# Kernel tuning notes

Measured on AMD Instinct MI355X. Metric: run time of the kernel, lower is better.

The kernel has to match this reference:

```python
import jax, jax.numpy as jnp
from jax import lax
import numpy as np

D_MODEL = 1024
BATCH = 32
SEQ = 256
DEPTH = 2
DEC_BATCH = 8
DEC_SEQ = 4096
PAST_LEN = 512

GRID_W = 64
D_A = 512
CONV_A = 31
D_B = 512
CONV_B = 3
N_HEADS = 8
HEAD_DIM = 64
D_C = N_HEADS * HEAD_DIM
WIN_ROWS = 8
WIN_COLS = 16
Q_BLOCK_COLS = 16
K_BLOCK_COLS = 32
N_COL_BLOCKS = GRID_W // Q_BLOCK_COLS
D_FF = 2816
N_MOD = 9
N_IN = 2 * D_A + 3 * D_B + 3 * D_C + 3 * D_MODEL
CTX_Q_BLOCK = 128
EPS = 1e-6
NEG_INF = -1e30


def _rms(x, g):
    xf = x.astype(jnp.float32)
    y = xf * lax.rsqrt(jnp.mean(jnp.square(xf), axis=-1, keepdims=True) + EPS)
    return (y * g.astype(jnp.float32)).astype(x.dtype)


def _layer_norm(x, g, b):
    xf = x.astype(jnp.float32)
    mu = jnp.mean(xf, axis=-1, keepdims=True)
    xc = xf - mu
    y = xc * lax.rsqrt(jnp.mean(jnp.square(xc), axis=-1, keepdims=True) + EPS)
    return (y * g.astype(jnp.float32) + b.astype(jnp.float32)).astype(x.dtype)


def _swiglu(u, w_gate, w_up, w_down):
    return (jax.nn.silu(u @ w_gate) * (u @ w_up)) @ w_down


def _modulation(cvec, w_ada, b_ada):
    m = (jax.nn.silu(cvec) @ w_ada + b_ada).reshape(cvec.shape[0], N_MOD, D_MODEL)
    return [m[:, i][:, None, :] for i in range(N_MOD)]


def _dwconv(x, w, b=None):
    k = w.shape[0]
    y = lax.conv_general_dilated(
        x, w[:, None, :].astype(x.dtype), window_strides=(1,),
        padding=[(k // 2, k // 2)], dimension_numbers=('NWC', 'WIO', 'NWC'),
        feature_group_count=x.shape[-1])
    return y if b is None else y + b


def _project(u, w_in):
    sizes = [D_A, D_A, D_B, D_B, D_B, D_C, D_C, D_C, D_MODEL, D_MODEL]
    idx = [int(i) for i in np.cumsum(sizes)]
    return jnp.split(u @ w_in, idx, axis=-1)


def _heads(t):
    return t.reshape(*t.shape[:-1], N_HEADS, HEAD_DIM)


def _context_attention(q, k, v):
    b, t = q.shape[:2]
    scale = HEAD_DIM ** -0.5
    qb = q.reshape(b, t // CTX_Q_BLOCK, CTX_Q_BLOCK, N_HEADS, HEAD_DIM).transpose(1, 0, 2, 3, 4)

    def block(qi):
        s = jnp.einsum('bqhd,bkhd->bhqk', qi, k).astype(jnp.float32) * scale
        p = jax.nn.softmax(s, axis=-1).astype(v.dtype)
        return jnp.einsum('bhqk,bkhd->bqhd', p, v)

    o = lax.map(block, qb)
    return o.transpose(1, 0, 2, 3, 4).reshape(b, t, D_C)


def _neighbourhood_attention(q, k, v, k_ctx, v_ctx, rpb):
    b, t = q.shape[:2]
    rows = t // GRID_W
    kr = min(WIN_ROWS, rows)
    n_loc = kr * K_BLOCK_COLS
    scale = HEAD_DIM ** -0.5
    qg = q.reshape(b, rows, N_COL_BLOCKS, Q_BLOCK_COLS, N_HEADS, HEAD_DIM)
    kg = k.reshape(b, rows, GRID_W, N_HEADS, HEAD_DIM)
    vg = v.reshape(b, rows, GRID_W, N_HEADS, HEAD_DIM)
    q_cols = np.arange(GRID_W).reshape(N_COL_BLOCKS, Q_BLOCK_COLS)
    win_start = np.clip(q_cols - WIN_COLS // 2, 0, GRID_W - WIN_COLS)
    blk_start = np.clip(np.arange(N_COL_BLOCKS) * Q_BLOCK_COLS - WIN_COLS // 2, 0, GRID_W - K_BLOCK_COLS)
    k_cols = blk_start[:, None] + np.arange(K_BLOCK_COLS)
    kc = k_cols[:, None, :]
    col_valid = (kc >= win_start[..., None]) & (kc < win_start[..., None] + WIN_COLS)
    mask = jnp.asarray(np.broadcast_to(col_valid[:, :, None, :],
                                       (N_COL_BLOCKS, Q_BLOCK_COLS, kr, K_BLOCK_COLS))
                       .reshape(N_COL_BLOCKS, Q_BLOCK_COLS, n_loc))
    dc = np.clip(kc - q_cols[..., None], -(WIN_COLS - 1), WIN_COLS - 1) + WIN_COLS - 1
    col_bias = rpb[:, :, dc]

    def row(r):
        rs = jnp.clip(r - kr // 2, 0, rows - kr)
        k_rows = lax.dynamic_slice_in_dim(kg, rs, kr, axis=1)
        v_rows = lax.dynamic_slice_in_dim(vg, rs, kr, axis=1)
        k_loc = jnp.take(k_rows, k_cols, axis=2).transpose(0, 2, 1, 3, 4, 5).reshape(
            b, N_COL_BLOCKS, n_loc, N_HEADS, HEAD_DIM)
        v_loc = jnp.take(v_rows, k_cols, axis=2).transpose(0, 2, 1, 3, 4, 5).reshape(
            b, N_COL_BLOCKS, n_loc, N_HEADS, HEAD_DIM)
        dr = rs + jnp.arange(kr) - r + WIN_ROWS - 1
        bias = jnp.take(col_bias, dr, axis=1).transpose(0, 2, 3, 1, 4).reshape(
            N_HEADS, N_COL_BLOCKS, Q_BLOCK_COLS, n_loc)
        qr = lax.dynamic_index_in_dim(qg, r, axis=1, keepdims=False)
        s_loc = jnp.einsum('bjqhd,bjkhd->bhjqk', qr, k_loc).astype(jnp.float32) * scale \
            + bias.astype(jnp.float32)
        s_loc = jnp.where(mask, s_loc, NEG_INF)
        s_ctx = jnp.einsum('bjqhd,bphd->bhjqp', qr, k_ctx).astype(jnp.float32) * scale
        p = jax.nn.softmax(jnp.concatenate([s_loc, s_ctx], axis=-1), axis=-1).astype(v.dtype)
        o = jnp.einsum('bhjqk,bjkhd->bjqhd', p[..., :n_loc], v_loc) \
            + jnp.einsum('bhjqp,bphd->bjqhd', p[..., n_loc:], v_ctx)
        return o.reshape(b, GRID_W, N_HEADS, HEAD_DIM)

    o = lax.map(row, jnp.arange(rows))
    return o.transpose(1, 0, 2, 3, 4).reshape(b, t, D_C)


def _layer(x, mods, p, ctx_kv):
    sh1, sc1, g1, sh2, sc2, g2, sh3, sc3, g3 = mods
    u = _rms(x, p['g_ff1']) * (1 + sc1) + sh1
    x = x + 0.5 * g1 * _swiglu(u, p['w_ff1_gate'], p['w_ff1_up'], p['w_ff1_down'])

    u = _rms(x, p['g_mix']) * (1 + sc2) + sh2
    a_val, a_gate, b_g, c_g, h_b, q, k, v, ga, gb, gc = _project(u, p['w_in'])
    ha = _dwconv(a_val * jax.nn.sigmoid(a_gate), p['conv_a_w'], p['conv_a_b'])
    ya = jax.nn.silu(_layer_norm(ha, p['ln_a_g'], p['ln_a_b'])) @ p['w_a_out']
    yb = (b_g * _dwconv(c_g * h_b, p['conv_b_w'])) @ p['w_b_out']
    q = _rms(_heads(q), p['q_norm_g'])
    k = _rms(_heads(k), p['k_norm_g'])
    v = _heads(v)
    if ctx_kv is None:
        o = _context_attention(q, k, v)
        new_kv = (k, v)
    else:
        o = _neighbourhood_attention(q, k, v, ctx_kv[0], ctx_kv[1], p['rpb'])
        new_kv = None
    yc = o @ p['w_c_out']
    m = jax.nn.sigmoid(ga) * ya + jax.nn.sigmoid(gb) * yb + jax.nn.sigmoid(gc) * yc
    x = x + g2 * (m @ p['w_merge'])

    u = _rms(x, p['g_ff2']) * (1 + sc3) + sh3
    x = x + 0.5 * g3 * _swiglu(u, p['w_ff2_gate'], p['w_ff2_up'], p['w_ff2_down'])
    return x, new_kv


def setup_inputs(seed: int = 0) -> dict:
    key = jax.random.key(seed)
    ks = jax.random.split(key, 32)
    f32 = jnp.float32

    def nrm(k, shape, scale):
        return jax.random.normal(k, shape, f32) * scale

    L, D = DEPTH, D_MODEL
    return {
        "x_prompt": nrm(ks[0], (BATCH, SEQ, D), 1.0),
        "x_sample": nrm(ks[1], (DEC_BATCH, DEC_SEQ, D), 1.0),
        "cache_k": nrm(ks[2], (DEC_BATCH, DEPTH, PAST_LEN, N_HEADS, HEAD_DIM), 1.0),
        "cache_v": nrm(ks[3], (DEC_BATCH, DEPTH, PAST_LEN, N_HEADS, HEAD_DIM), 1.0),
        "c": nrm(ks[4], (DEC_BATCH, D), 1.0),
        "c_ctx": nrm(ks[5], (D,), 1.0),
        "w_ada": nrm(ks[6], (L, D, N_MOD * D), 0.5 * D ** -0.5),
        "b_ada": nrm(ks[7], (L, N_MOD * D), 0.02),
        "g_ff1": 1.0 + nrm(ks[8], (L, D), 0.02),
        "w_ff1_gate": nrm(ks[9], (L, D, D_FF), D ** -0.5),
        "w_ff1_up": nrm(ks[10], (L, D, D_FF), D ** -0.5),
        "w_ff1_down": nrm(ks[11], (L, D_FF, D), D_FF ** -0.5),
        "g_mix": 1.0 + nrm(ks[12], (L, D), 0.02),
        "w_in": nrm(ks[13], (L, D, N_IN), D ** -0.5),
        "conv_a_w": nrm(ks[14], (L, CONV_A, D_A), CONV_A ** -0.5),
        "conv_a_b": nrm(ks[15], (L, D_A), 0.02),
        "ln_a_g": 1.0 + nrm(ks[16], (L, D_A), 0.02),
        "ln_a_b": nrm(ks[17], (L, D_A), 0.02),
        "w_a_out": nrm(ks[18], (L, D_A, D), D_A ** -0.5),
        "conv_b_w": nrm(ks[19], (L, CONV_B, D_B), CONV_B ** -0.5),
        "w_b_out": nrm(ks[20], (L, D_B, D), D_B ** -0.5),
        "q_norm_g": 1.0 + nrm(ks[21], (L, HEAD_DIM), 0.02),
        "k_norm_g": 1.0 + nrm(ks[22], (L, HEAD_DIM), 0.02),
        "rpb": nrm(ks[23], (L, N_HEADS, 2 * WIN_ROWS - 1, 2 * WIN_COLS - 1), 0.1),
        "w_c_out": nrm(ks[24], (L, D_C, D), D_C ** -0.5),
        "w_merge": nrm(ks[25], (L, D, D), D ** -0.5),
        "g_ff2": 1.0 + nrm(ks[26], (L, D), 0.02),
        "w_ff2_gate": nrm(ks[27], (L, D, D_FF), D ** -0.5),
        "w_ff2_up": nrm(ks[28], (L, D, D_FF), D ** -0.5),
        "w_ff2_down": nrm(ks[29], (L, D_FF, D), D_FF ** -0.5),
    }


def reference(x_prompt, x_sample, cache_k, cache_v, c, c_ctx, w_ada, b_ada,
              g_ff1, w_ff1_gate, w_ff1_up, w_ff1_down, g_mix, w_in,
              conv_a_w, conv_a_b, ln_a_g, ln_a_b, w_a_out, conv_b_w, w_b_out,
              q_norm_g, k_norm_g, rpb, w_c_out, w_merge,
              g_ff2, w_ff2_gate, w_ff2_up, w_ff2_down):
    h_ctx = x_prompt
    h_lat = x_sample
    new_ks = []
    new_vs = []
    for l in range(DEPTH):
        p = {
            'g_ff1': g_ff1[l], 'w_ff1_gate': w_ff1_gate[l], 'w_ff1_up': w_ff1_up[l],
            'w_ff1_down': w_ff1_down[l], 'g_mix': g_mix[l], 'w_in': w_in[l],
            'conv_a_w': conv_a_w[l], 'conv_a_b': conv_a_b[l], 'ln_a_g': ln_a_g[l],
            'ln_a_b': ln_a_b[l], 'w_a_out': w_a_out[l], 'conv_b_w': conv_b_w[l],
            'w_b_out': w_b_out[l], 'q_norm_g': q_norm_g[l], 'k_norm_g': k_norm_g[l],
            'rpb': rpb[l], 'w_c_out': w_c_out[l], 'w_merge': w_merge[l],
            'g_ff2': g_ff2[l], 'w_ff2_gate': w_ff2_gate[l], 'w_ff2_up': w_ff2_up[l],
            'w_ff2_down': w_ff2_down[l],
        }
        mods_ctx = _modulation(c_ctx[None, :], w_ada[l], b_ada[l])
        mods_lat = _modulation(c, w_ada[l], b_ada[l])
        h_ctx, kv = _layer(h_ctx, mods_ctx, p, None)
        new_ks.append(kv[0])
        new_vs.append(kv[1])
        h_lat, _ = _layer(h_lat, mods_lat, p, (cache_k[:, l], cache_v[:, l]))
    new_k = jnp.stack(new_ks, axis=1)
    new_v = jnp.stack(new_vs, axis=1)
    return (h_ctx, h_lat, new_k, new_v)
```

## Files before the change

kernel.hip:

```cpp
#include <hip/hip_runtime.h>
#include <hip/hip_cooperative_groups.h>
#include <cstdio>
#include <cstdint>
namespace cg = cooperative_groups;

#define LAS __attribute__((address_space(3)))
typedef unsigned short bf16_t;
typedef short bf16x8 __attribute__((ext_vector_type(8)));
typedef short s16x4 __attribute__((ext_vector_type(4)));
typedef float f32x4 __attribute__((ext_vector_type(4)));
typedef unsigned u32x4 __attribute__((ext_vector_type(4)));
typedef unsigned u32x2 __attribute__((ext_vector_type(2)));

constexpr int DM = 1024, NCTX = 8192, NLAT = 32768, MTOK = NCTX + NLAT;
constexpr int DFF = 2816, NIN = 7168, NMODV = 9, MODW = 9 * 1024;
constexpr int NWAVES = 8, NTHR = 512;
constexpr float EPS = 1e-6f;

constexpr size_t MiB = 1u << 20;
constexpr size_t WS_MODS = 1 * MiB;
constexpr size_t WS_W = 2 * MiB;
constexpr size_t W_GU1 = WS_W, W_D1 = W_GU1 + 11 * MiB, W_IN = W_D1 + 11 * MiB / 2, W_B = W_IN + 14 * MiB, W_C = W_B + MiB, W_A = W_C + MiB,
                 W_M = W_A + MiB, W_GU2 = W_M + 2 * MiB, W_D2 = W_GU2 + 11 * MiB;
constexpr size_t WS_U = 54 * MiB, WS_H = 134 * MiB;
// ... 257 lines not shown
                            *(f32x4*)p = acc[ai][bj][m][0]; *(f32x4*)(p + 4) = acc[ai][bj][m][1]; }
                    }
                    __builtin_amdgcn_sched_barrier(0);
                }
        } else {
            const bool isk = pn >= 12; bf16_t* O = isk ? Kb : Q; const float* gn = isk ? kg : qg;
            const int head = 4 * ((pn - 10) & 1) + wc; const bool wnew = isk && (u.pm < 32);
            f32x4 gv[2][2];
#pragma unroll
            for (int bj = 0; bj < 2; ++bj)
#pragma unroll
                for (int n = 0; n < 2; ++n) gv[bj][n] = *(const f32x4*)(gn + 32 * bj + 8 * fq + 4 * n);
#pragma unroll
            for (int ai = 0; ai < 2; ++ai)
#pragma unroll
                for (int m = 0; m < 4; ++m) {
                    const int row = row0 + ai * HALF + m * 16;
                    float ss = 0.f;
#pragma unroll
                    for (int bj = 0; bj < 2; ++bj)
#pragma unroll
                        for (int n = 0; n < 2; ++n) { const f32x4 x = acc[ai][bj][m][n]; ss += (x[0] * x[0] + x[1] * x[1]) + (x[2] * x[2] + x[3] * x[3]); }
                    ss += __shfl_xor(ss, 16); ss += __shfl_xor(ss, 32);
                    const float rinv = __builtin_amdgcn_rsqf(ss * (1.f / 64.f) + EPS);
#pragma unroll
                    for (int bj = 0; bj < 2; ++bj) {
                        const f32x4 y0 = acc[ai][bj][m][0] * rinv * gv[bj][0], y1 = acc[ai][bj][m][1] * rinv * gv[bj][1];
                        const int col = head * 64 + 32 * bj + 8 * fq;
                        *(u32x4*)(O + (size_t)row * 512 + col) = pack8(y0, y1);
                        if (wnew) { float* p = newk + ((size_t)(u.pm * 2 + layer) * 256 + (row - u.pm * BM)) * 512 + col; *(f32x4*)p = y0; *(f32x4*)(p + 4) = y1; }
                    }
                    __builtin_amdgcn_sched_barrier(0);
                }
        }
    }
};

struct EpiGates {
    static constexpr bool PERM = true;
    bf16_t* GS;
    __device__ __forceinline__ void operator()(const Acc& acc, const Unit& u, int wr, int wc, int fr, int fq) const {
        const int gi = u.pn >> 2; const int bi = gi == 0 ? 2 : gi - 1; bf16_t* O = GS + (size_t)bi * GS_STRIDE;
        const int row0 = u.pm * BM + wr * 64 + fr, col0 = (u.pn & 3) * BM + wc * 32 + 8 * fq;
#pragma unroll
        for (int ai = 0; ai < 2; ++ai)
#pragma unroll
            for (int m = 0; m < 4; ++m)
#pragma unroll
                for (int bj = 0; bj < 2; ++bj) {
                    f32x4 h0, h1;
#pragma unroll
                    for (int j = 0; j < 4; ++j) { h0[j] = sigmoidf_(acc[ai][bj][m][0][j]); h1[j] = sigmoidf_(acc[ai][bj][m][1][j]); }
                    *(u32x4*)(O + (size_t)(row0 + ai * HALF + m * 16) * DM + col0 + bj * HALF) = pack8(h0, h1);
                    __builtin_amdgcn_sched_barrier(0);
                }
    }
};

struct EpiM {
    static constexpr bool PERM = true;
    const bf16_t* GS; bf16_t* Mo;
    __device__ __forceinline__ void operator()(const Acc& acc, const Unit& u, int wr, int wc, int fr, int fq) const {
        const bf16_t* Gs = GS + (size_t)u.seg * GS_STRIDE;
        const int row0 = u.pm * BM + wr * 64 + fr, col0 = u.pn * BM + wc * 32 + 8 * fq;
#pragma unroll
        for (int ai = 0; ai < 2; ++ai) {
            u32x4 gw[4][2], mw[4][2];
#pragma unroll
            for (int m = 0; m < 4; ++m)
#pragma unroll
                for (int bj = 0; bj < 2; ++bj) {
                    const size_t off = (size_t)(row0 + ai * HALF + m * 16) * DM + col0 + bj * HALF;
                    gw[m][bj] = *(const u32x4*)(Gs + off);
                    mw[m][bj] = (u32x4){0u, 0u, 0u, 0u};
                    if (u.seg != 0) mw[m][bj] = *(const u32x4*)(Mo + off);
                }
            __builtin_amdgcn_sched_barrier(0);
#pragma unroll
            for (int m = 0; m < 4; ++m)
#pragma unroll
                for (int bj = 0; bj < 2; ++bj) {
                    const size_t off = (size_t)(row0 + ai * HALF + m * 16) * DM + col0 + bj * HALF;
                    const u32x4 g4 = gw[m][bj], m4 = mw[m][bj];
                    f32x4 h0, h1;
                    h0[0] = bflo(g4.x) * acc[ai][bj][m][0][0] + bflo(m4.x); h0[1] = bfhi(g4.x) * acc[ai][bj][m][0][1] + bfhi(m4.x);
                    h0[2] = bflo(g4.y) * acc[ai][bj][m][0][2] + bflo(m4.y); h0[3] = bfhi(g4.y) * acc[ai][bj][m][0][3] + bfhi(m4.y);
                    h1[0] = bflo(g4.z) * acc[ai][bj][m][1][0] + bflo(m4.z); h1[1] = bfhi(g4.z) * acc[ai][bj][m][1][1] + bfhi(m4.z);
                    h1[2] = bflo(g4.w) * acc[ai][bj][m][1][2] + bflo(m4.w); h1[3] = bfhi(g4.w) * acc[ai][bj][m][1][3] + bfhi(m4.w);
                    *(u32x4*)(Mo + off) = pack8(h0, h1);
                }
            __builtin_amdgcn_sched_barrier(0);
        }
    }
};
}

struct Args { const float* in[32]; };
__device__ __forceinline__ const float* inp(const Args& a, int i) { return a.in[i + opaque_zero()]; }

__device__ __forceinline__ void cvt_block(const float* W, int N, int K, int k0, int n0, bf16_t* WT, int dst_row0, float* scr, int lane) {
#pragma unroll 8
    for (int i = 0; i < 32; ++i) { const int kk = 2 * i + (lane >> 5); scr[kk * 33 + (lane & 31)] = W[(size_t)(k0 + kk) * N + n0 + (lane & 31)]; }
    LDS_WAIT();
    const int c = lane & 7;
#pragma unroll
    for (int j = 0; j < 4; ++j) { const int n = (lane >> 3) + 8 * j; const float* s = scr + (8 * c) * 33 + n;
        u32x4 o; o.x = pk2(s[0 * 33], s[1 * 33]); o.y = pk2(s[2 * 33], s[3 * 33]); o.z = pk2(s[4 * 33], s[5 * 33]); o.w = pk2(s[6 * 33], s[7 * 33]);
        *(u32x4*)(WT + (size_t)(dst_row0 + n) * K + k0 + 8 * c) = o; }
    LDS_WAIT();
}
__device__ __forceinline__ int win_dst(int n) {
    if (n < 512) return 256 * (n >> 7) + (n & 127);
    if (n < 1024) { const int s = n - 512; return 256 * (s >> 7) + 128 + (s & 127); }
    if (n < 1536) return 2048 + (n - 1024);
    if (n < 2048) { const int s = n - 1536; return 1024 + 256 * (s >> 7) + (s & 127); }
    if (n < 2560) { const int s = n - 2048; return 1024 + 256 * (s >> 7) + 128 + (s & 127); }
    if (n < 3584) { const int base = n < 3072 ? 2560 : 3072; const int s = n - base, head = s >> 6, dim = s & 63;
        return base + 256 * (head >> 2) + 128 * (dim >> 5) + 32 * (head & 3) + (dim & 31); }
    return n;
}
__device__ __forceinline__ void convert_weights(const Args& a, int l, unsigned char* lds, int gw, int ngw, int wave, int lane) {
    float* scr = (float*)(lds + wave * 8448);
    unsigned char* ws = (unsigned char*)inp(a, 31);
    constexpr int I_GU = 16 * 88, I_D = 44 * 32, I_IN = 16 * 224, I_O = 8 * 32, I_M = 16 * 32;
    constexpr int NIT = 6 * I_GU + I_IN + 3 * I_O + I_M;
    static_assert(I_GU == I_D, "");
    for (int it = gw; it < NIT; it += ngw) {
        int r = it;
        if (r < 6 * I_GU) {
            const int which = r / I_GU; r -= which * I_GU;
            const int ff = which / 3, kind = which % 3;
            if (kind < 2) {
                const float* W = inp(a, (ff ? 27 : 9) + kind) + (size_t)l * DM * DFF;
                const int kb = r / 88, nb = r % 88, n0 = nb * 32;
                cvt_block(W, DFF, DM, kb * 64, n0, (bf16_t*)(ws + (ff ? W_GU2 : W_GU1)), 256 * (n0 >> 7) + 128 * kind + (n0 & 127), scr, lane);
            } else {
                const float* W = inp(a, ff ? 29 : 11) + (size_t)l * DFF * DM;
                const int kb = r / 32, nb = r % 32;
                cvt_block(W, DM, DFF, kb * 64, nb * 32, (bf16_t*)(ws + (ff ? W_D2 : W_D1)), nb * 32, scr, lane);
            }
            continue;
        }
        r -= 6 * I_GU;
        if (r < I_IN) { const int kb = r / 224, nb = r % 224; cvt_block(inp(a, 13) + (size_t)l * DM * NIN, NIN, DM, kb * 64, nb * 32, (bf16_t*)(ws + W_IN), win_dst(nb * 32), scr, lane); continue; }
        r -= I_IN;
        if (r < 3 * I_O) { const int which = r / I_O; r -= which * I_O; const int kb = r / 32, nb = r % 32;
            const float* W = inp(a, which == 0 ? 18 : (which == 1 ? 20 : 24)) + (size_t)l * 512 * DM;
            cvt_block(W, DM, 512, kb * 64, nb * 32, (bf16_t*)(ws + (which == 0 ? W_A : (which == 1 ? W_B : W_C))), nb * 32, scr, lane); continue; }
        r -= 3 * I_O;
        { const int kb = r / 32, nb = r % 32; cvt_block(inp(a, 25) + (size_t)l * DM * DM, DM, DM, kb * 64, nb * 32, (bf16_t*)(ws + W_M), nb * 32, scr, lane); }
    }
}

__device__ __forceinline__ void compute_mods(const Args& a, unsigned char* lds, int tid, int wave, int lane) {
    float* sT = (float*)lds;
    float* red = (float*)(lds + 49152);
    const float* c = inp(a, 4); const float* cctx = inp(a, 5);
    for (int k = tid; k < DM; k += NTHR) {
        sT[k * 12 + 0] = siluf_(cctx[k]);
#pragma unroll
        for (int v = 1; v < 9; ++v) sT[k * 12 + v] = siluf_(c[(v - 1) * DM + k]);
        sT[k * 12 + 9] = 0.f; sT[k * 12 + 10] = 0.f; sT[k * 12 + 11] = 0.f;
    }
    __syncthreads();
    float* mods = (float*)((unsigned char*)inp(a, 31) + WS_MODS);
    for (int unit = blockIdx.x; unit < 288; unit += gridDim.x) {
        const int l = unit / 144, cb = unit % 144, col = cb * 64 + lane;
        const float* W = inp(a, 6) + (size_t)l * DM * MODW + col;
        float acc[9];
#pragma unroll
        for (int v = 0; v < 9; ++v) acc[v] = 0.f;
#pragma unroll 8
        for (int kk = 0; kk < 128; ++kk) {
            const int k = wave * 128 + kk;
            const float w = W[(size_t)k * MODW];
            const f32x4 s0 = *(const f32x4*)(sT + k * 12), s1 = *(const f32x4*)(sT + k * 12 + 4), s2 = *(const f32x4*)(sT + k * 12 + 8);
            acc[0] += s0[0] * w; acc[1] += s0[1] * w; acc[2] += s0[2] * w; acc[3] += s0[3] * w;
            acc[4] += s1[0] * w; acc[5] += s1[1] * w; acc[6] += s1[2] * w; acc[7] += s1[3] * w; acc[8] += s2[0] * w;
        }
#pragma unroll
        for (int v = 0; v < 9; ++v) red[(wave * 9 + v) * 64 + lane] = acc[v];
        __syncthreads();
        for (int idx = tid; idx < 576; idx += NTHR) {
            const int v = idx >> 6, ln = idx & 63; float s = inp(a, 7)[(size_t)l * MODW + cb * 64 + ln];
#pragma unroll
            for (int w = 0; w < 8; ++w) s += red[(w * 9 + v) * 64 + ln];
            mods[((size_t)l * 9 + v) * MODW + cb * 64 + ln] = s;
        }
        __syncthreads();
    }
}

__device__ __forceinline__ void adaln_phase(const float* in0, const float* in1, const float* g, const float* modl, int ish, bf16_t* U, int gw, int ngw, int lane) {
    for (int row = gw; row < MTOK; row += ngw) {
        const float* xr = (row < NCTX ? in0 : in1) + (size_t)row * DM;
        const int v = row < NCTX ? 0 : 1 + ((row - NCTX) >> 12);
        const float* sh = modl + (size_t)v * MODW + ish * DM; const float* sc = sh + DM;
        f32x4 x[4]; float ss = 0.f;
#pragma unroll
        for (int j = 0; j < 4; ++j) { x[j] = *(const f32x4*)(xr + 256 * j + 4 * lane); ss += (x[j][0] * x[j][0] + x[j][1] * x[j][1]) + (x[j][2] * x[j][2] + x[j][3] * x[j][3]); }
        const float rinv = __builtin_amdgcn_rsqf(wave_sum(ss) * (1.f / DM) + EPS);
#pragma unroll
        for (int j = 0; j < 4; ++j) {
            const int c = 256 * j + 4 * lane;
            const f32x4 gg = *(const f32x4*)(g + c), s1 = *(const f32x4*)(sc + c), s0 = *(const f32x4*)(sh + c);
            const f32x4 y = x[j] * rinv * gg * (s1 + 1.f) + s0;
            u32x2 w; w.x = pk2(y[0], y[1]); w.y = pk2(y[2], y[3]);
            *(u32x2*)(U + (size_t)row * DM + c) = w;
        }
    }
}

namespace att {
constexpr int TK = 128, PITCH = 272, KS_OFF = 0, VS_OFF = TK * PITCH, RPB_OFF = 2 * TK * PITCH;
typedef short v4i16_t __attribute__((ext_vector_type(4)));
__device__ __forceinline__ s16x4 vtr(const LAS char* p) { return __builtin_bit_cast(s16x4, __builtin_amdgcn_ds_read_tr16_b64_v4i16((LAS v4i16_t*)p)); }

struct TileSrc { const bf16_t* k; const bf16_t* v; };

template <bool LOCAL>
__device__ __forceinline__ void tile_compute(const LAS char* ldsb, const bf16x8 (&qf)[2], f32x4 (&O)[4], float& mrun, float& lrun,
                                             int hl, int koff, int fr, int fq, int lane, const float* rpbrow, const int (&dci)[8], unsigned vmask) {
    constexpr int NMT = LOCAL ? 4 : 8;
#define ATT_KEYOFF(mt) (LOCAL ? (((mt) >> 1) * 64 + koff + 16 * ((mt) & 1)) : 16 * (mt))
    f32x4 s[NMT];
#pragma unroll
    for (int mt = 0; mt < NMT; ++mt) {
        s[mt] = (f32x4){0.f, 0.f, 0.f, 0.f};
#pragma unroll
        for (int ks = 0; ks < 2; ++ks) {
            const bf16x8 kf = *(const LAS bf16x8*)(ldsb + KS_OFF + (ATT_KEYOFF(mt) + fr) * PITCH + hl * 128 + ks * 64 + fq * 16);
            s[mt] = __builtin_amdgcn_mfma_f32_16x16x32_bf16(kf, qf[ks], s[mt], 0, 0, 0);
        }
    }
    float tmax = -1e30f;
#pragma unroll
    for (int mt = 0; mt < NMT; ++mt)
#pragma unroll
        for (int j = 0; j < 4; ++j) {
            float v = s[mt][j] * 0.125f;
            if (LOCAL) { v += rpbrow[(mt >> 1) * 32 + dci[(mt & 1) * 4 + j]]; if (!((vmask >> ((mt & 1) * 4 + j)) & 1u)) v = -1e30f; }
            s[mt][j] = v; tmax = fmaxf(tmax, v);
        }
    tmax = fmaxf(tmax, __shfl_xor(tmax, 16)); tmax = fmaxf(tmax, __shfl_xor(tmax, 32));
    const float mnew = fmaxf(mrun, tmax), alpha = __expf(mrun - mnew);
    float psum = 0.f;
#pragma unroll
    for (int mt = 0; mt < NMT; ++mt)
#pragma unroll
        for (int j = 0; j < 4; ++j) { const float p = __expf(s[mt][j] - mnew); s[mt][j] = p; psum += p; }
    lrun = lrun * alpha + psum; mrun = mnew;
#pragma unroll
    for (int dt = 0; dt < 4; ++dt) O[dt] = O[dt] * alpha;
    const int g = lane >> 4, q = (lane & 15) >> 2, p4 = lane & 3;
#pragma unroll
    for (int kk = 0; kk < NMT / 2; ++kk) {
        bf16x8 pb;
        { const u32x4 w = pg8::pack8(s[2 * kk], s[2 * kk + 1]); pb = __builtin_bit_cast(bf16x8, w); }
#pragma unroll
        for (int dt = 0; dt < 4; ++dt) {
            const LAS char* vb = ldsb + VS_OFF + hl * 128 + 32 * dt + 8 * p4;
            const s16x4 v0 = vtr(vb + (ATT_KEYOFF(2 * kk) + 4 * g + q) * PITCH);
            const s16x4 v1 = vtr(vb + (ATT_KEYOFF(2 * kk + 1) + 4 * g + q) * PITCH);
            bf16x8 vf; vf[0] = v0[0]; vf[1] = v0[1]; vf[2] = v0[2]; vf[3] = v0[3]; vf[4] = v1[0]; vf[5] = v1[1]; vf[6] = v1[2]; vf[7] = v1[3];
            O[dt] = __builtin_amdgcn_mfma_f32_16x16x32_bf16(vf, pb, O[dt], 0, 0, 0);
        }
    }
#undef ATT_KEYOFF
}

template <bool LATENT>
__device__ __forceinline__ void unit(unsigned char* lds, bf16_t* QO, const bf16_t* Kb, const bf16_t* Vb, const bf16_t* CK, const bf16_t* CV, const float* rpb_l,
                                     int qrow0  , int keyrow0  , int hp, int r  ,
                                     int tid, int wave, int lane) {
    const LAS char* ldsb = (const LAS char*)(LAS unsigned char*)lds;
    const int hl = wave >> 2, J = wave & 3, fr = lane & 15, fq = lane >> 4;
    const int rs = LATENT ? min(max(r - 4, 0), 56) : 0;
    constexpr int NT = LATENT ? 8 : 2;
    int dci[8]; unsigned vmask = 0u; int koff = 0;
    if (LATENT) {
        const int qc = 16 * J + fr, wstart = min(max(qc - 8, 0), 48);
        koff = min(max(16 * J - 8, 0), 32);
#pragma unroll
        for (int mt = 0; mt < 2; ++mt)
#pragma unroll
            for (int j = 0; j < 4; ++j) { const int kc = koff + 16 * mt + 4 * fq + j;
                dci[mt * 4 + j] = min(max(kc - qc, -15), 15) + 15;
                if (kc >= wstart && kc < wstart + 16) vmask |= 1u << (mt * 4 + j); }
        float* tb = (float*)(lds + RPB_OFF);
        for (int i = tid; i < 2 * 15 * 32; i += NTHR) { const int h2 = i / 480, rem = i % 480, dr = rem >> 5, dc = rem & 31;
            tb[i] = dc < 31 ? rpb_l[((2 * hp + h2) * 15 + dr) * 31 + dc] : 0.f; }
    } else {
#pragma unroll
        for (int i = 0; i < 8; ++i) dci[i] = 0;
    }
    bf16x8 qf[2];
    { const bf16_t* qp = QO + (size_t)(qrow0 + 16 * J + fr) * 512 + (2 * hp + hl) * 64 + 8 * fq;
      qf[0] = *(const bf16x8*)qp; qf[1] = *(const bf16x8*)(qp + 32); }
    f32x4 O[4];
#pragma unroll
    for (int dt = 0; dt < 4; ++dt) O[dt] = (f32x4){0.f, 0.f, 0.f, 0.f};
    float mrun = -1e30f, lrun = 0.f;
    const int key0 = tid >> 4, part = tid & 15;
    u32x4 kreg[4], vreg[4];
    auto tsrc = [&](int t) -> TileSrc {
        TileSrc s;
        if (LATENT) {
            if (t < 4) { s.k = CK + (size_t)(t * TK) * 512 + hp * 128; s.v = CV + (size_t)(t * TK) * 512 + hp * 128; }
            else { const size_t ro = (size_t)(keyrow0 + (rs + 2 * (t - 4)) * 64) * 512 + hp * 128; s.k = Kb + ro; s.v = Vb + ro; }
        } else { const size_t ro = (size_t)(keyrow0 + t * TK) * 512 + hp * 128; s.k = Kb + ro; s.v = Vb + ro; }
        return s;
    };
    { const TileSrc s0 = tsrc(0);
#pragma unroll
      for (int i = 0; i < 4; ++i) { const size_t o = (size_t)(key0 + 32 * i) * 512 + part * 8; kreg[i] = *(const u32x4*)(s0.k + o); vreg[i] = *(const u32x4*)(s0.v + o); } }
    for (int t = 0; t < NT; ++t) {
        __syncthreads();
#pragma unroll
        for (int i = 0; i < 4; ++i) { const int lo = (key0 + 32 * i) * PITCH + part * 16;
            *(u32x4*)(lds + KS_OFF + lo) = kreg[i]; *(u32x4*)(lds + VS_OFF + lo) = vreg[i]; }
        __syncthreads();
        if (t + 1 < NT) { const TileSrc s1 = tsrc(t + 1);
#pragma unroll
            for (int i = 0; i < 4; ++i) { const size_t o = (size_t)(key0 + 32 * i) * 512 + part * 8; kreg[i] = *(const u32x4*)(s1.k + o); vreg[i] = *(const u32x4*)(s1.v + o); } }
        if (LATENT && t >= 4) {
            const int dr = (rs + 2 * (t - 4)) - r + 7;
            const float* rpbrow = (const float*)(lds + RPB_OFF) + (hl * 15 + dr) * 32;
            tile_compute<true>(ldsb, qf, O, mrun, lrun, hl, koff, fr, fq, lane, rpbrow, dci, vmask);
        } else {
            tile_compute<false>(ldsb, qf, O, mrun, lrun, hl, 0, fr, fq, lane, nullptr, dci, 0u);
        }
    }
    lrun += __shfl_xor(lrun, 16); lrun += __shfl_xor(lrun, 32);
    const float linv = 1.f / lrun;
    bf16_t* op = QO + (size_t)(qrow0 + 16 * J + fr) * 512 + (2 * hp + hl) * 64 + 4 * fq;
#pragma unroll
    for (int dt = 0; dt < 4; ++dt) { u32x2 w; w.x = cvt_pk_bf16(O[dt][0] * linv, O[dt][1] * linv); w.y = cvt_pk_bf16(O[dt][2] * linv, O[dt][3] * linv); *(u32x2*)(op + 16 * dt) = w; }
    __syncthreads();
}
}

__device__ __forceinline__ void conva_unit(unsigned char* lds, const bf16_t* GLU, bf16_t* AOUT, const float* cw, const float* cb, const float* lg, const float* lb,
                                           int rowbase, int len, int t0, int tid, int wave, int lane) {
    bf16_t* in_s = (bf16_t*)lds;
    float* hs = (float*)(lds + 62 * 512 * 2);
    for (int idx = tid; idx < 62 * 64; idx += NTHR) {
        const int i = idx >> 6, ch = idx & 63, p = t0 - 15 + i;
        u32x4 v = (u32x4){0u, 0u, 0u, 0u};
        if (p >= 0 && p < len) v = *(const u32x4*)(GLU + (size_t)(rowbase + p) * 512 + ch * 8);
        *(u32x4*)(in_s + i * 512 + ch * 8) = v;
    }
    float w[31];
#pragma unroll
    for (int j = 0; j < 31; ++j) w[j] = cw[j * 512 + tid];
    const float bias = cb[tid];
    __syncthreads();
    float col[62];
#pragma unroll
    for (int i = 0; i < 62; ++i) col[i] = __uint_as_float((unsigned)in_s[i * 512 + tid] << 16);
#pragma unroll
    for (int tt = 0; tt < 32; ++tt) {
        float acc = bias;
#pragma unroll
        for (int j = 0; j < 31; ++j) acc += col[tt + j] * w[j];
        hs[tt * 512 + tid] = acc;
    }
    __syncthreads();
#pragma unroll
    for (int q = 0; q < 4; ++q) {
        const int tt = wave * 4 + q;
        const f32x4 a = *(const f32x4*)(hs + tt * 512 + lane * 8), b = *(const f32x4*)(hs + tt * 512 + lane * 8 + 4);
        const float mean = wave_sum((a[0] + a[1]) + (a[2] + a[3]) + (b[0] + b[1]) + (b[2] + b[3])) * (1.f / 512.f);
        const f32x4 da = a - mean, db = b - mean;
        const float var = wave_sum((da[0] * da[0] + da[1] * da[1]) + (da[2] * da[2] + da[3] * da[3]) + (db[0] * db[0] + db[1] * db[1]) + (db[2] * db[2] + db[3] * db[3])) * (1.f / 512.f);
        const float rstd = __builtin_amdgcn_rsqf(var + EPS);
        const f32x4 g0 = *(const f32x4*)(lg + lane * 8), g1 = *(const f32x4*)(lg + lane * 8 + 4), b0 = *(const f32x4*)(lb + lane * 8), b1 = *(const f32x4*)(lb + lane * 8 + 4);
        f32x4 y0 = da * rstd * g0 + b0, y1 = db * rstd * g1 + b1;
#pragma unroll
        for (int j = 0; j < 4; ++j) { y0[j] = siluf_(y0[j]); y1[j] = siluf_(y1[j]); }
        *(u32x4*)(AOUT + (size_t)(rowbase + t0 + tt) * 512 + lane * 8) = pg8::pack8(y0, y1);
    }
    __syncthreads();
}

__device__ __forceinline__ void convb_phase(bf16_t* BG, const bf16_t* CH, const float* w3, int gtid, int nthreads) {
    for (int idx = gtid; idx < MTOK * 64; idx += nthreads) {
        const int row = idx >> 6, ch = idx & 63;
        int pos, len; if (row < NCTX) { pos = row & 255; len = 256; } else { pos = (row - NCTX) & 4095; len = 4096; }
        const u32x4 z = (u32x4){0u, 0u, 0u, 0u};
        const u32x4 c1 = *(const u32x4*)(CH + (size_t)row * 512 + ch * 8);
        const u32x4 c0 = pos > 0 ? *(const u32x4*)(CH + (size_t)(row - 1) * 512 + ch * 8) : z;
        const u32x4 c2 = pos < len - 1 ? *(const u32x4*)(CH + (size_t)(row + 1) * 512 + ch * 8) : z;
        const u32x4 bg = *(const u32x4*)(BG + (size_t)row * 512 + ch * 8);
        f32x4 wa[3], wb[3];
#pragma unroll
        for (int j = 0; j < 3; ++j) { wa[j] = *(const f32x4*)(w3 + j * 512 + ch * 8); wb[j] = *(const f32x4*)(w3 + j * 512 + ch * 8 + 4); }
        f32x4 y0, y1;
#define CB_(o, k, W, c0w, c1w, c2w, bgw, F) o[k] = F(bgw) * (F(c0w) * W[0][k] + F(c1w) * W[1][k] + F(c2w) * W[2][k])
        CB_(y0, 0, wa, c0.x, c1.x, c2.x, bg.x, bflo); CB_(y0, 1, wa, c0.x, c1.x, c2.x, bg.x, bfhi);
        CB_(y0, 2, wa, c0.y, c1.y, c2.y, bg.y, bflo); CB_(y0, 3, wa, c0.y, c1.y, c2.y, bg.y, bfhi);
        CB_(y1, 0, wb, c0.z, c1.z, c2.z, bg.z, bflo); CB_(y1, 1, wb, c0.z, c1.z, c2.z, bg.z, bfhi);
        CB_(y1, 2, wb, c0.w, c1.w, c2.w, bg.w, bflo); CB_(y1, 3, wb, c0.w, c1.w, c2.w, bg.w, bfhi);
#undef CB_
        *(u32x4*)(BG + (size_t)row * 512 + ch * 8) = pg8::pack8(y0, y1);
    }
}

#ifndef PHASE_MASK
#define PHASE_MASK 0xFFFFF
#endif
#define PH_ON(n) ((PHASE_MASK >> (n)) & 1)
#ifndef LAST_PHASE
#define LAST_PHASE 99
#endif
#define PHX(n) if (l * 12 + (n) <= LAST_PHASE)

__global__ void __launch_bounds__(NTHR, 2) fwd_megakernel(Args a) {
    extern __shared__ __attribute__((aligned(16))) unsigned char lds[];
    cg::grid_group grid = cg::this_grid();
    const int G = gridDim.x, bx = blockIdx.x;
    PG8_LAS unsigned char* ldsg = (PG8_LAS unsigned char*)lds;
    unsigned bar_epoch = 0;
    grid.sync();
#define GSYNC() do { asm volatile("s_waitcnt vmcnt(0) lgkmcnt(0)" ::: "memory"); __syncthreads(); ++bar_epoch; \
        if (threadIdx.x == 0) { unsigned* ctr_ = (unsigned*)inp(a, 31); \
            __builtin_amdgcn_fence(__ATOMIC_RELEASE, "agent"); asm volatile("s_waitcnt vmcnt(0)" ::: "memory"); \
            __hip_atomic_fetch_add(ctr_, 1u, __ATOMIC_RELAXED, __HIP_MEMORY_SCOPE_AGENT); \
            const unsigned want_ = bar_epoch * gridDim.x; unsigned spins_ = 0; \
            while (__hip_atomic_load(ctr_, __ATOMIC_RELAXED, __HIP_MEMORY_SCOPE_AGENT) < want_ && ++spins_ < (1u << 24)) __builtin_amdgcn_s_sleep(2); \
            __builtin_amdgcn_fence(__ATOMIC_ACQUIRE, "agent"); asm volatile("s_waitcnt vmcnt(0)" ::: "memory"); } \
        __syncthreads(); } while (0)
#define TIDS const int tid = threadIdx.x + opaque_vzero(), lane = tid & 63, wave = __builtin_amdgcn_readfirstlane(tid >> 6); \
             const int gw = bx * NWAVES + wave, ngw = G * NWAVES, gtid = bx * NTHR + tid, nthreads = G * NTHR; (void)gw; (void)ngw; (void)gtid; (void)nthreads; (void)lane;
#define BASES const int z_ = opaque_zero(); unsigned char* ws = (unsigned char*)inp(a, 31); float* out = (float*)inp(a, 30); const int lp = l + z_; const int bxp = bx + z_, Gp = G + z_; (void)bxp; (void)Gp; \
              const float* modl = (const float*)(ws + WS_MODS) + (size_t)lp * 9 * MODW; (void)modl; (void)out;

    {
        TIDS
#if PH_ON(0)
        compute_mods(a, lds, tid, wave, lane);
#endif
        unsigned char* ws = (unsigned char*)inp(a, 31);
        bf16_t* CK = (bf16_t*)(ws + WS_CK); bf16_t* CV = (bf16_t*)(ws + WS_CV);
        for (int i = gtid; i < 2 * 524288; i += nthreads) {
            const int which = i >= 524288; const int j = which ? i - 524288 : i;
            const float* src = inp(a, which ? 3 : 2) + (size_t)j * 8; bf16_t* dst = (which ? CV : CK) + (size_t)j * 8;
            const f32x4 x0 = *(const f32x4*)src, x1 = *(const f32x4*)(src + 4);
            u32x4 w; w.x = pk2(x0[0], x0[1]); w.y = pk2(x0[2], x0[3]); w.z = pk2(x1[0], x1[1]); w.w = pk2(x1[2], x1[3]);
            *(u32x4*)dst = w;
        }
    }
    GSYNC();

    for (int l = 0; l < 2; ++l) {
        PHX(1) {
            TIDS BASES
#if PH_ON(1)
            convert_weights(a, lp, lds, gw, ngw, wave, lane);
#endif
#if PH_ON(2)
            const float* xin0 = lp == 0 ? inp(a, 0) : out;
            const float* xin1 = lp == 0 ? inp(a, 1) - (size_t)NCTX * DM : out;
            adaln_phase(xin0, xin1, inp(a, 8) + lp * DM, modl, 0, (bf16_t*)(ws + WS_U), gw, ngw, lane);
#endif
        }
        GSYNC();
#if PH_ON(3)
        PHX(2) { BASES
          pg8::Gemm g{(const bf16_t*)(ws + WS_U), (const bf16_t*)(ws + W_GU1), 0, 0, MTOK, 2 * DFF, DM}; pg8::Order S; S.init(MTOK, 2 * DFF, Gp, bxp, 1);
          pg8::EpiSwiGLU E{(bf16_t*)(ws + WS_H)}; pg8::gemm_phase<pg8::EpiSwiGLU, true, true>(ldsg, g, S, E); }
#endif
        GSYNC();
#if PH_ON(4)
        PHX(3) { BASES
          const float* xin0 = lp == 0 ? inp(a, 0) : out;
          const float* xin1 = lp == 0 ? inp(a, 1) - (size_t)NCTX * DM : out;
          pg8::Gemm g{(const bf16_t*)(ws + WS_H), (const bf16_t*)(ws + W_D1), 0, 0, MTOK, DM, DFF}; pg8::Order S; S.init(MTOK, DM, Gp, bxp, 1);
          pg8::EpiResid E{xin0, xin1, out, modl + 2 * DM, 0.5f}; pg8::gemm_phase<pg8::EpiResid, true, true>(ldsg, g, S, E); }
#endif
        GSYNC();
#if PH_ON(14)
        PHX(4) { TIDS BASES
          adaln_phase(out, out, inp(a, 12) + lp * DM, modl, 3, (bf16_t*)(ws + WS_U), gw, ngw, lane); }
#endif
        GSYNC();
#if PH_ON(5)
        PHX(5) { BASES
          float* newk = out + (size_t)MTOK * DM; float* newv = newk + (size_t)32 * 2 * 256 * 512;
          pg8::Gemm g{(const bf16_t*)(ws + WS_U), (const bf16_t*)(ws + W_IN), 0, 0, MTOK, 4096, DM}; pg8::Order S; S.init(MTOK, 4096, Gp, bxp, 1);
          pg8::EpiWin E{(bf16_t*)(ws + WS_GLU), (bf16_t*)(ws + WS_CH), (bf16_t*)(ws + WS_BG), (bf16_t*)(ws + WS_Q), (bf16_t*)(ws + WS_K), (bf16_t*)(ws + WS_V),
                        inp(a, 21) + lp * 64, inp(a, 22) + lp * 64, newk, newv, lp};
          pg8::gemm_phase<pg8::EpiWin, true, true>(ldsg, g, S, E); }
#endif
        GSYNC();
        PHX(6) {
            TIDS BASES
            bf16_t* Q = (bf16_t*)(ws + WS_Q); const bf16_t* Kb = (const bf16_t*)(ws + WS_K); const bf16_t* Vb = (const bf16_t*)(ws + WS_V);
#if PH_ON(11)
            {
            const bf16_t* CK = (const bf16_t*)(ws + WS_CK); const bf16_t* CV = (const bf16_t*)(ws + WS_CV);
            const float* rpb_l = inp(a, 23) + (size_t)lp * 8 * 15 * 31;
            for (int u = bxp; u < 2048; u += Gp) {
                const int b = u >> 8, hp = (u >> 6) & 3, r = u & 63;
                const size_t co = (size_t)((b * 2 + lp) * 512) * 512;
                att::unit<true>(lds, Q, Kb, Vb, CK + co, CV + co, rpb_l, NCTX + b * 4096 + r * 64, NCTX + b * 4096, hp, r, tid, wave, lane);
            }
            for (int u = bxp; u < 512; u += Gp) {
                const int b = u >> 4, hp = (u >> 2) & 3, qb = u & 3;
                att::unit<false>(lds, Q, Kb, Vb, nullptr, nullptr, nullptr, b * 256 + qb * 64, b * 256, hp, 0, tid, wave, lane);
            }
            }
#endif
#if PH_ON(12)
            {
            const float* cw = inp(a, 14) + (size_t)lp * 31 * 512; const float* cb = inp(a, 15) + lp * 512; const float* lg = inp(a, 16) + lp * 512; const float* lb = inp(a, 17) + lp * 512;
            for (int u = bxp; u < 1280; u += Gp) {
                int rowbase, len, t0;
                if (u < 256) { rowbase = (u >> 3) * 256; len = 256; t0 = (u & 7) * 32; }
                else { const int v = u - 256; rowbase = NCTX + (v >> 7) * 4096; len = 4096; t0 = (v & 127) * 32; }
                conva_unit(lds, (const bf16_t*)(ws + WS_GLU), (bf16_t*)(ws + WS_AOUT), cw, cb, lg, lb, rowbase, len, t0, tid, wave, lane);
            }
            }
#endif
#if PH_ON(13)
            convb_phase((bf16_t*)(ws + WS_BG), (const bf16_t*)(ws + WS_CH), inp(a, 19) + (size_t)lp * 3 * 512, gtid, nthreads);
#endif
        }
        GSYNC();
#if PH_ON(6)
        PHX(7) { BASES
          const bf16_t* Wg = (const bf16_t*)(ws + W_IN) + (size_t)4096 * DM;
          pg8::Gemm g{(const bf16_t*)(ws + WS_U), Wg, 0, 0, MTOK, 3072, DM}; pg8::Order S; S.init(MTOK, 3072, Gp, bxp, 1);
          pg8::EpiGates E{(bf16_t*)(ws + WS_GS)}; pg8::gemm_phase<pg8::EpiGates, true, true>(ldsg, g, S, E); }
#endif
        GSYNC();
#if PH_ON(7)
        PHX(8) { BASES
          pg8::Gemm g{(const bf16_t*)(ws + WS_BG), (const bf16_t*)(ws + W_B), BR_STRIDE, WO_STRIDE, MTOK, DM, 512}; pg8::Order S; S.init(MTOK, DM, Gp, bxp, 3);
          pg8::EpiM E{(const bf16_t*)(ws + WS_GS), (bf16_t*)(ws + WS_U)}; pg8::gemm_phase<pg8::EpiM, true, true>(ldsg, g, S, E); }
#endif
        GSYNC();
#if PH_ON(8)
        PHX(9) { BASES
          pg8::Gemm g{(const bf16_t*)(ws + WS_U), (const bf16_t*)(ws + W_M), 0, 0, MTOK, DM, DM}; pg8::Order S; S.init(MTOK, DM, Gp, bxp, 1);
          pg8::EpiResid E{out, out, out, modl + 5 * DM, 1.0f}; pg8::gemm_phase<pg8::EpiResid, true, true>(ldsg, g, S, E); }
#endif
        GSYNC();
#if PH_ON(14)
        PHX(10) { TIDS BASES
          adaln_phase(out, out, inp(a, 26) + lp * DM, modl, 6, (bf16_t*)(ws + WS_U), gw, ngw, lane); }
#endif
        GSYNC();
#if PH_ON(9)
        PHX(11) { BASES
          pg8::Gemm g{(const bf16_t*)(ws + WS_U), (const bf16_t*)(ws + W_GU2), 0, 0, MTOK, 2 * DFF, DM}; pg8::Order S; S.init(MTOK, 2 * DFF, Gp, bxp, 1);
          pg8::EpiSwiGLU E{(bf16_t*)(ws + WS_H)}; pg8::gemm_phase<pg8::EpiSwiGLU, true, true>(ldsg, g, S, E); }
#endif
        GSYNC();
#if PH_ON(10)
        PHX(12) { BASES
          pg8::Gemm g{(const bf16_t*)(ws + WS_H), (const bf16_t*)(ws + W_D2), 0, 0, MTOK, DM, DFF}; pg8::Order S; S.init(MTOK, DM, Gp, bxp, 1);
          pg8::EpiResid E{out, out, out, modl + 8 * DM, 0.5f}; pg8::gemm_phase<pg8::EpiResid, true, true>(ldsg, g, S, E); }
#endif
        if (l == 0) GSYNC();
    }
}

extern "C" void kernel_launch(void* const* d_in, const int* in_sizes, int n_in, void* d_out, int out_size, void* d_ws, size_t ws_size, hipStream_t stream) {
    static int grid = 0;
    if (grid == 0) {
        if (n_in != 30 || ws_size < WS_END) { fprintf(stderr, "kernel_launch: unexpected inputs (n_in %d, ws %zu)\n", n_in, ws_size); grid = -1; return; }
        int dev = 0, cus = 0, per_cu = 0;
        hipGetDevice(&dev);
        hipDeviceGetAttribute(&cus, hipDeviceAttributeMultiprocessorCount, dev);
        hipFuncSetAttribute((const void*)fwd_megakernel, hipFuncAttributeMaxDynamicSharedMemorySize, LDS_BYTES);
        hipOccupancyMaxActiveBlocksPerMultiprocessor(&per_cu, (const void*)fwd_megakernel, NTHR, LDS_BYTES);
        if (per_cu < 1) per_cu = 1;
        (void)hipGetLastError();
        grid = cus;
        if (grid > 256) grid = 256;
    }
    if (grid < 0) return;
    Args a{};
    for (int i = 0; i < 30; ++i) a.in[i] = (const float*)d_in[i];
    a.in[30] = (const float*)d_out; a.in[31] = (const float*)d_ws;
    (void)hipMemsetAsync(d_ws, 0, 256, stream);
    void* args[] = {&a};
    hipError_t e = hipLaunchCooperativeKernel((const void*)fwd_megakernel, dim3(grid), dim3(NTHR), args, LDS_BYTES, stream);
    if (e != hipSuccess) fprintf(stderr, "cooperative launch failed: %s (grid %d)\n", hipGetErrorString(e), grid);
}
```

Baseline: 5.882 ms.

## Use hierarchical per-XCD grid barrier and double-buffer attention K/V register prefetch

Replaces the flat single-counter grid barrier with a two-level barrier. Workgroups first arrive on a per-XCD counter, then one representative per XCD arrives on a top-level counter, which cuts atomic contention on a single cache line across dies. Separately, the attention tile loop now holds two register sets of K/V, so the global load for tile t+2 overlaps compute of tile t, and it uses lighter raw s_barrier calls. Risks include extra register pressure, a larger zeroed workspace, reliance on the XCC_ID hardware register, and subtle correctness issues in the barrier generation logic.

```diff
diff --git a/kernel.hip b/kernel.hip
--- a/kernel.hip
+++ b/kernel.hip
@@ -583,7 +583,7 @@
     for (int dt = 0; dt < 4; ++dt) O[dt] = (f32x4){0.f, 0.f, 0.f, 0.f};
     float mrun = -1e30f, lrun = 0.f;
     const int key0 = tid >> 4, part = tid & 15;
-    u32x4 kreg[4], vreg[4];
+    u32x4 kA[4], vA[4], kB[4], vB[4];
     auto tsrc = [&](int t) -> TileSrc {
         TileSrc s;
         if (LATENT) {
@@ -592,26 +592,32 @@
         } else { const size_t ro = (size_t)(keyrow0 + t * TK) * 512 + hp * 128; s.k = Kb + ro; s.v = Vb + ro; }
         return s;
     };
-    { const TileSrc s0 = tsrc(0);
-#pragma unroll
-      for (int i = 0; i < 4; ++i) { const size_t o = (size_t)(key0 + 32 * i) * 512 + part * 8; kreg[i] = *(const u32x4*)(s0.k + o); vreg[i] = *(const u32x4*)(s0.v + o); } }
-    for (int t = 0; t < NT; ++t) {
-        __syncthreads();
-#pragma unroll
-        for (int i = 0; i < 4; ++i) { const int lo = (key0 + 32 * i) * PITCH + part * 16;
-            *(u32x4*)(lds + KS_OFF + lo) = kreg[i]; *(u32x4*)(lds + VS_OFF + lo) = vreg[i]; }
-        __syncthreads();
-        if (t + 1 < NT) { const TileSrc s1 = tsrc(t + 1);
-#pragma unroll
-            for (int i = 0; i < 4; ++i) { const size_t o = (size_t)(key0 + 32 * i) * 512 + part * 8; kreg[i] = *(const u32x4*)(s1.k + o); vreg[i] = *(const u32x4*)(s1.v + o); } }
-        if (LATENT && t >= 4) {
-            const int dr = (rs + 2 * (t - 4)) - r + 7;
-            const float* rpbrow = (const float*)(lds + RPB_OFF) + (hl * 15 + dr) * 32;
-            tile_compute<true>(ldsb, qf, O, mrun, lrun, hl, koff, fr, fq, lane, rpbrow, dci, vmask);
-        } else {
-            tile_compute<false>(ldsb, qf, O, mrun, lrun, hl, 0, fr, fq, lane, nullptr, dci, 0u);
-        }
-    }
+#define ATT_GLOAD(KR, VR, t) do { const TileSrc s_ = tsrc(t); _Pragma("unroll") for (int i = 0; i < 4; ++i) { const size_t o = (size_t)(key0 + 32 * i) * 512 + part * 8; \
+        KR[i] = *(const u32x4*)(s_.k + o); VR[i] = *(const u32x4*)(s_.v + o); } } while (0)
+#define ATT_BAR() do { asm volatile("s_waitcnt lgkmcnt(0)" ::: "memory"); __builtin_amdgcn_s_barrier(); asm volatile("" ::: "memory"); } while (0)
+#define ATT_LSTORE(KR, VR) do { _Pragma("unroll") for (int i = 0; i < 4; ++i) { const int lo = (key0 + 32 * i) * PITCH + part * 16; \
+        *(u32x4*)(lds + KS_OFF + lo) = KR[i]; *(u32x4*)(lds + VS_OFF + lo) = VR[i]; } } while (0)
+#define ATT_COMPUTE(t) do { if (LATENT && (t) >= 4) { const int dr = (rs + 2 * ((t) - 4)) - r + 7; \
+            const float* rpbrow = (const float*)(lds + RPB_OFF) + (hl * 15 + dr) * 32; \
+            tile_compute<true>(ldsb, qf, O, mrun, lrun, hl, koff, fr, fq, lane, rpbrow, dci, vmask); \
+        } else { tile_compute<false>(ldsb, qf, O, mrun, lrun, hl, 0, fr, fq, lane, nullptr, dci, 0u); } } while (0)
+    ATT_GLOAD(kA, vA, 0); ATT_GLOAD(kB, vB, 1);
+    for (int t = 0; t < NT; t += 2) {
+        ATT_BAR();
+        ATT_LSTORE(kA, vA);
+        ATT_BAR();
+        if (t + 2 < NT) ATT_GLOAD(kA, vA, t + 2);
+        ATT_COMPUTE(t);
+        ATT_BAR();
+        ATT_LSTORE(kB, vB);
+        ATT_BAR();
+        if (t + 3 < NT) ATT_GLOAD(kB, vB, t + 3);
+        ATT_COMPUTE(t + 1);
+    }
+#undef ATT_GLOAD
+#undef ATT_BAR
+#undef ATT_LSTORE
+#undef ATT_COMPUTE
     lrun += __shfl_xor(lrun, 16); lrun += __shfl_xor(lrun, 32);
     const float linv = 1.f / lrun;
     bf16_t* op = QO + (size_t)(qrow0 + 16 * J + fr) * 512 + (2 * hp + hl) * 64 + 4 * fq;
@@ -687,6 +693,75 @@
     }
 }
 
+#define XB_TMO      128
+#define XB_XCNT(j)  (256  + 64 * (j))
+#define XB_XSUB(j)  (1280 + 64 * (j))
+#define XB_XGEN(j)  (2304 + 64 * (j))
+#define XB_TOP      3328
+#define XB_TOPGEN   3392
+#define XCD_BAR_WORDS 3456
+#define XB_SPIN_CAP (1u << 18)
+
+__device__ __forceinline__ unsigned xb_ld(unsigned* p)              { return __hip_atomic_load(p, __ATOMIC_RELAXED, __HIP_MEMORY_SCOPE_AGENT); }
+__device__ __forceinline__ unsigned xb_add(unsigned* p, unsigned v) { return __hip_atomic_fetch_add(p, v, __ATOMIC_RELAXED, __HIP_MEMORY_SCOPE_AGENT); }
+__device__ __forceinline__ unsigned xb_xcc_id() { return (unsigned)__builtin_amdgcn_s_getreg((3 << 11) | 20) & 0xFu; }
+#define XB_SPIN(cond, bar) do { unsigned _sp = 0; while (cond) { __builtin_amdgcn_s_sleep(1); \
+    if ((++_sp & 255u) == 0u) { if (xb_ld(&(bar)[XB_TMO])) break; if (_sp > XB_SPIN_CAP) { atomicAdd(&(bar)[XB_TMO], 1u); break; } } } } while (0)
+
+struct XcdBarrier {
+    unsigned* bar; unsigned x;
+    volatile LAS unsigned* st;
+};
+
+__device__ __forceinline__ XcdBarrier xcd_barrier_post(unsigned* bar, volatile LAS unsigned* st) {
+    XcdBarrier b; b.bar = bar; b.x = xb_xcc_id(); b.st = st;
+    if (threadIdx.x == 0) (void)xb_add(&bar[XB_XCNT(b.x)], 1u);
+    return b;
+}
+__device__ __forceinline__ void xcd_barrier_complete(unsigned* bar, unsigned x, unsigned& nloc, unsigned& nx) {
+    const unsigned G = gridDim.x * gridDim.y * gridDim.z;
+    unsigned sum, cnt, mine, sp = 0u;
+    for (;;) {
+        sum = 0u; cnt = 0u; mine = 0u;
+#pragma unroll
+        for (unsigned j = 0; j < 16; ++j) { const unsigned c = xb_ld(&bar[XB_XCNT(j)]); sum += c; cnt += (c > 0u) ? 1u : 0u; mine = (j == x) ? c : mine; }
+        if (sum == G) break;
+        __builtin_amdgcn_s_sleep(1);
+        if ((++sp & 255u) == 0u) { if (xb_ld(&bar[XB_TMO])) break; if (sp > XB_SPIN_CAP) { atomicAdd(&bar[XB_TMO], 1u); break; } }
+    }
+    nloc = mine > 0u ? mine : 1u; nx = cnt > 0u ? cnt : 1u;
+}
+
+__device__ __forceinline__ void xcd_barrier(const XcdBarrier& b) {
+    asm volatile("s_waitcnt vmcnt(0)" ::: "memory");
+    __syncthreads();
+    if (threadIdx.x == 0) {
+        unsigned* bar = b.bar;
+        __builtin_amdgcn_s_waitcnt(0);
+        unsigned nloc = b.st[0], nx = b.st[1];
+        if (nloc == 0u) { xcd_barrier_complete(bar, b.x, nloc, nx); b.st[0] = nloc; b.st[1] = nx; }
+        const unsigned old = xb_add(&bar[XB_XSUB(b.x)], 1u);
+        const unsigned gen = old / nloc;
+        if (old + 1u == (gen + 1u) * nloc) {
+            __builtin_amdgcn_fence(__ATOMIC_RELEASE, "agent");
+            asm volatile("s_waitcnt vmcnt(0)" ::: "memory");
+            const unsigned og = xb_add(&bar[XB_TOP], 1u);
+            const unsigned tg = og / nx;
+            if (og + 1u == (tg + 1u) * nx) xb_add(&bar[XB_TOPGEN], 1u);
+            else XB_SPIN(xb_ld(&bar[XB_TOPGEN]) == tg, bar);
+            __builtin_amdgcn_fence(__ATOMIC_ACQUIRE, "agent");
+            xb_add(&bar[XB_XGEN(b.x)], 1u);
+            asm volatile("s_waitcnt vmcnt(0)" ::: "memory");
+        } else {
+            XB_SPIN(xb_ld(&bar[XB_XGEN(b.x)]) == gen, bar);
+            __builtin_amdgcn_fence(__ATOMIC_ACQUIRE, "agent");
+            asm volatile("s_waitcnt vmcnt(0)" ::: "memory");
+        }
+    }
+    __syncthreads();
+}
+
+
 #ifndef PHASE_MASK
 #define PHASE_MASK 0xFFFFF
 #endif
@@ -701,16 +776,12 @@
     cg::grid_group grid = cg::this_grid();
     const int G = gridDim.x, bx = blockIdx.x;
     PG8_LAS unsigned char* ldsg = (PG8_LAS unsigned char*)lds;
-    unsigned bar_epoch = 0;
     grid.sync();
-#define GSYNC() do { asm volatile("s_waitcnt vmcnt(0) lgkmcnt(0)" ::: "memory"); __syncthreads(); ++bar_epoch; \
-        if (threadIdx.x == 0) { unsigned* ctr_ = (unsigned*)inp(a, 31); \
-            __builtin_amdgcn_fence(__ATOMIC_RELEASE, "agent"); asm volatile("s_waitcnt vmcnt(0)" ::: "memory"); \
-            __hip_atomic_fetch_add(ctr_, 1u, __ATOMIC_RELAXED, __HIP_MEMORY_SCOPE_AGENT); \
-            const unsigned want_ = bar_epoch * gridDim.x; unsigned spins_ = 0; \
-            while (__hip_atomic_load(ctr_, __ATOMIC_RELAXED, __HIP_MEMORY_SCOPE_AGENT) < want_ && ++spins_ < (1u << 24)) __builtin_amdgcn_s_sleep(2); \
-            __builtin_amdgcn_fence(__ATOMIC_ACQUIRE, "agent"); asm volatile("s_waitcnt vmcnt(0)" ::: "memory"); } \
-        __syncthreads(); } while (0)
+    volatile LAS unsigned* bst = (volatile LAS unsigned*)((LAS unsigned char*)lds + LDS_BYTES - 64);
+    if (threadIdx.x < 16) bst[threadIdx.x] = 0u;
+    __syncthreads();
+    (void)xcd_barrier_post((unsigned*)inp(a, 31), bst);
+#define GSYNC() do { XcdBarrier b_; b_.bar = (unsigned*)inp(a, 31); b_.x = xb_xcc_id(); b_.st = (volatile LAS unsigned*)((LAS unsigned char*)lds + LDS_BYTES - 64); xcd_barrier(b_); } while (0)
 #define TIDS const int tid = threadIdx.x + opaque_vzero(), lane = tid & 63, wave = __builtin_amdgcn_readfirstlane(tid >> 6); \
              const int gw = bx * NWAVES + wave, ngw = G * NWAVES, gtid = bx * NTHR + tid, nthreads = G * NTHR; (void)gw; (void)ngw; (void)gtid; (void)nthreads; (void)lane;
 #define BASES const int z_ = opaque_zero(); unsigned char* ws = (unsigned char*)inp(a, 31); float* out = (float*)inp(a, 30); const int lp = l + z_; const int bxp = bx + z_, Gp = G + z_; (void)bxp; (void)Gp; \
@@ -865,7 +936,7 @@
     Args a{};
     for (int i = 0; i < 30; ++i) a.in[i] = (const float*)d_in[i];
     a.in[30] = (const float*)d_out; a.in[31] = (const float*)d_ws;
-    (void)hipMemsetAsync(d_ws, 0, 256, stream);
+    (void)hipMemsetAsync(d_ws, 0, 16384, stream);
     void* args[] = {&a};
     hipError_t e = hipLaunchCooperativeKernel((const void*)fwd_megakernel, dim3(grid), dim3(NTHR), args, LDS_BYTES, stream);
     if (e != hipSuccess) fprintf(stderr, "cooperative launch failed: %s (grid %d)\n", hipGetErrorString(e), grid);
```

Result: faster. 5.673 ms (-3.6%).
